# Optimization experiments

Hardware: AMD Instinct MI355X
Metric: run time of the kernel (lower is better)

Reference implementation:

```python
"""Hybrid streaming-encoder trunk: 4 post-norm (DeepNorm) residual layers over a shared
residual stream, interleaving two chunk-causal token mixers.

  layer i uses mixer (i mod 2):
    0 -> A: chunked softmax attention with a learned clipped relative-position bias
            (each frame reads its own 64-frame chunk and the previous 8 chunks)
    1 -> B: forgetting attention (FoX): softmax logits + sum_{s<j<=t} log f_j,
            per-frame causal, swept in 128-query blocks
  Each mixer branch is widened Mamba-block style: its single input projection
  yields q | k | v | z, and the attention output is multiplied by SiLU(z)
  before the output projection. There is no separate channel mixer.
  x <- LayerNorm(alpha * x + mixer(x)),  alpha = (2*DEPTH)^(1/4).

Inputs:  x (BATCH, SEQ, D_MODEL) float32 plus per-layer parameters.
Output:  (BATCH, SEQ, D_MODEL).
"""
import math
import jax, jax.numpy as jnp
from jax import lax

D_MODEL = 1024
BATCH = 8
SEQ = 8192
DEPTH = 4

CHUNK = 64
N_PAST_CHUNKS = 8
N_MIXERS = 2
N_HEADS = 16
HEAD_DIM = 64
MIX_WIDTH = N_HEADS * HEAD_DIM
MAX_REL = 128
Q_BLOCK = 128
N_A_LAYERS = (DEPTH + N_MIXERS - 1) // N_MIXERS
N_B_LAYERS = DEPTH // N_MIXERS
LN_EPS = 1e-5
NEG_INF = -1e30
DEEPNORM_ALPHA = (2.0 * DEPTH) ** 0.25
DEEPNORM_BETA = (8.0 * DEPTH) ** -0.25


def layer_norm(x, g, b):
    xf = x.astype(jnp.float32)
    mu = jnp.mean(xf, axis=-1, keepdims=True)
    var = jnp.mean(jnp.square(xf - mu), axis=-1, keepdims=True)
    y = (xf - mu) * lax.rsqrt(var + LN_EPS) * g.astype(jnp.float32) + b.astype(jnp.float32)
    return y.astype(x.dtype)


def split_heads(t):
    b, s, _ = t.shape
    return t.reshape(b, s, N_HEADS, HEAD_DIM).transpose(0, 2, 1, 3)


def merge_heads(t):
    b, h, s, d = t.shape
    return t.transpose(0, 2, 1, 3).reshape(b, s, h * d)


def chunk_relpos_attention(q, k, v, rel_bias):
    """q,k,v: (B,H,S,dh); rel_bias: (H, 2*MAX_REL+1). Each chunk attends to the
    gathered band of its own chunk plus the N_PAST_CHUNKS previous chunks."""
    b, h, s, d = q.shape
    n_chunks = s // CHUNK
    pad = N_PAST_CHUNKS * CHUNK
    band = (N_PAST_CHUNKS + 1) * CHUNK
    kp = jnp.pad(k, ((0, 0), (0, 0), (pad, 0), (0, 0)))
    vp = jnp.pad(v, ((0, 0), (0, 0), (pad, 0), (0, 0)))
    qi = jnp.arange(CHUNK)[:, None]
    kj = jnp.arange(band)[None, :]
    rel_idx = jnp.clip(qi - kj + pad, -MAX_REL, MAX_REL) + MAX_REL
    bias = rel_bias.astype(jnp.float32)[:, rel_idx]
    scale = 1.0 / math.sqrt(d)

    def one_chunk(c):
        start = c * CHUNK
        qc = lax.dynamic_slice_in_dim(q, start, CHUNK, axis=2)
        kc = lax.dynamic_slice_in_dim(kp, start, band, axis=2)
        vc = lax.dynamic_slice_in_dim(vp, start, band, axis=2)
        logits = jnp.einsum('bhqd,bhkd->bhqk', qc, kc).astype(jnp.float32) * scale + bias
        valid = (start - pad + jnp.arange(band)) >= 0
        logits = jnp.where(valid[None, None, None, :], logits, NEG_INF)
        p = jax.nn.softmax(logits, axis=-1).astype(v.dtype)
        return jnp.einsum('bhqk,bhkd->bhqd', p, vc)

    out = lax.map(one_chunk, jnp.arange(n_chunks))
    return out.transpose(1, 2, 0, 3, 4).reshape(b, h, s, d)


def forgetting_attention(q, k, v, log_f):
    """q,k,v: (B,H,S,dh); log_f: (B,H,S) float32 log forget gates.
    logit[t,s] = q_t.k_s/sqrt(dh) + F[t] - F[s], F = cumsum(log f), s <= t."""
    b, h, s, d = q.shape
    n_blocks = s // Q_BLOCK
    cum_f = jnp.cumsum(log_f, axis=-1)
    q_blocks = q.reshape(b, h, n_blocks, Q_BLOCK, d).transpose(2, 0, 1, 3, 4)
    f_blocks = cum_f.reshape(b, h, n_blocks, Q_BLOCK).transpose(2, 0, 1, 3)
    kpos = jnp.arange(s)
    scale = 1.0 / math.sqrt(d)

    def one_block(args):
        qb, fb, blk = args
        qpos = blk * Q_BLOCK + jnp.arange(Q_BLOCK)
        logits = jnp.einsum('bhqd,bhkd->bhqk', qb, k).astype(jnp.float32) * scale
        logits = logits + fb[..., :, None] - cum_f[..., None, :]
        mask = kpos[None, :] <= qpos[:, None]
        logits = jnp.where(mask[None, None], logits, NEG_INF)
        p = jax.nn.softmax(logits, axis=-1).astype(v.dtype)
        return jnp.einsum('bhqk,bhkd->bhqd', p, v)

    out = lax.map(one_block, (q_blocks, f_blocks, jnp.arange(n_blocks)))
    return out.transpose(1, 2, 0, 3, 4).reshape(b, h, s, d)


def mixer_a(x, w_in, rel_bias, w_out):
    h = x @ w_in
    q, k, v, z = jnp.split(h, 4, axis=-1)
    o = merge_heads(chunk_relpos_attention(split_heads(q), split_heads(k), split_heads(v), rel_bias))
    return (o * jax.nn.silu(z)) @ w_out


def mixer_b(x, w_in, w_f, b_f, w_out):
    h = x @ w_in
    q, k, v, z = jnp.split(h, 4, axis=-1)
    log_f = jax.nn.log_sigmoid((x @ w_f + b_f).astype(jnp.float32))
    log_f = log_f.transpose(0, 2, 1)
    o = merge_heads(forgetting_attention(split_heads(q), split_heads(k), split_heads(v), log_f))
    return (o * jax.nn.silu(z)) @ w_out


def _in_proj(key, n):
    w = jax.random.normal(key, (n, D_MODEL, 4 * MIX_WIDTH), jnp.float32) * D_MODEL ** -0.5
    col_scale = jnp.concatenate([
        jnp.ones((2 * MIX_WIDTH,), jnp.float32),
        jnp.full((MIX_WIDTH,), DEEPNORM_BETA, jnp.float32),
        jnp.ones((MIX_WIDTH,), jnp.float32)])
    return w * col_scale


def _out_proj(key, n):
    return jax.random.normal(key, (n, MIX_WIDTH, D_MODEL), jnp.float32) * (MIX_WIDTH ** -0.5) * DEEPNORM_BETA


def setup_inputs(seed: int = 0) -> dict:
    key = jax.random.key(seed)
    ks = jax.random.split(key, 10)
    x = jax.random.normal(ks[0], (BATCH, SEQ, D_MODEL), jnp.float32)
    w_in_a = _in_proj(ks[1], N_A_LAYERS)
    rel_bias_a = jax.random.normal(ks[2], (N_A_LAYERS, N_HEADS, 2 * MAX_REL + 1), jnp.float32) * 0.1
    w_out_a = _out_proj(ks[3], N_A_LAYERS)
    w_in_b = _in_proj(ks[4], N_B_LAYERS)
    w_f_b = jax.random.normal(ks[5], (N_B_LAYERS, D_MODEL, N_HEADS), jnp.float32) * D_MODEL ** -0.5
    b_f_b = 2.0 + 0.5 * jax.random.normal(ks[6], (N_B_LAYERS, N_HEADS), jnp.float32)
    w_out_b = _out_proj(ks[7], N_B_LAYERS)
    ln_g = 1.0 + 0.05 * jax.random.normal(ks[8], (DEPTH, D_MODEL), jnp.float32)
    ln_b = 0.02 * jax.random.normal(ks[9], (DEPTH, D_MODEL), jnp.float32)
    return {"x": x, "w_in_a": w_in_a, "rel_bias_a": rel_bias_a, "w_out_a": w_out_a,
            "w_in_b": w_in_b, "w_f_b": w_f_b, "b_f_b": b_f_b, "w_out_b": w_out_b,
            "ln_g": ln_g, "ln_b": ln_b}


def reference(x, w_in_a, rel_bias_a, w_out_a, w_in_b, w_f_b, b_f_b, w_out_b, ln_g, ln_b):
    for i in range(DEPTH):
        j = i // N_MIXERS
        if i % N_MIXERS == 0:
            y = mixer_a(x, w_in_a[j], rel_bias_a[j], w_out_a[j])
        else:
            y = mixer_b(x, w_in_b[j], w_f_b[j], b_f_b[j], w_out_b[j])
        x = layer_norm(DEEPNORM_ALPHA * x + y, ln_g[i], ln_b[i])
    return x
```

## Files before the change

kernel.hip:

```cpp
#include <hip/hip_runtime.h>
#include <hip/hip_cooperative_groups.h>
#include <cstdio>
#include <cstdint>
namespace cg = cooperative_groups;

typedef unsigned short bf16_t;
typedef short bf16x8 __attribute__((ext_vector_type(8)));
typedef float f32x4 __attribute__((ext_vector_type(4)));
typedef float f32x16 __attribute__((ext_vector_type(16)));
typedef unsigned u32x4 __attribute__((ext_vector_type(4)));
typedef unsigned u32x2 __attribute__((ext_vector_type(2)));

constexpr int DM = 1024, NB = 8, SEQ = 8192, MTOK = NB * SEQ, NH = 16, DEPTH = 4;
constexpr float LN_EPS = 1e-5f;
constexpr float ALPHA = 1.681792830507429f;
constexpr float LOG2E = 1.4426950408889634f;
constexpr int LDS_PHASE_BYTES = 131072;
constexpr int LDS_BYTES = LDS_PHASE_BYTES + 16;

constexpr size_t WS_XB = 0;
constexpr size_t WS_QKVZ = WS_XB + (size_t)MTOK * 1024 * 2;
constexpr size_t WS_VT = WS_QKVZ + (size_t)MTOK * 4096 * 2;
constexpr size_t WS_G = WS_VT + (size_t)MTOK * 1024 * 2;
constexpr size_t WS_WIN = WS_G + (size_t)MTOK * 1024 * 2;
constexpr size_t WS_WOUT = WS_WIN + (size_t)DEPTH * 4096 * 1024 * 2;
constexpr size_t WS_F = WS_WOUT + (size_t)DEPTH * 1024 * 1024 * 2;
constexpr size_t WS_NRM = WS_F + (size_t)NB * NH * SEQ * 4;
constexpr size_t WS_CTR = WS_NRM + (size_t)2 * 1024 * 128 * 4;
constexpr size_t WS_STATS = WS_CTR + 256;
constexpr size_t WS_XBAR = WS_STATS + (size_t)MTOK * 2 * 4;
constexpr size_t WS_END = WS_XBAR + 16384;

extern __shared__ __attribute__((aligned(16))) unsigned char g_shm[];

struct Params {
    const float* x; const float* w_in_a; const float* rel_bias_a; const float* w_out_a;
    const float* w_in_b; const float* w_f_b; const float* b_f_b; const float* w_out_b;
    const float* ln_g; const float* ln_b;
    float* out; unsigned char* ws;
};

typedef __bf16 bf16x2_t __attribute__((ext_vector_type(2)));
typedef float f32x2_t __attribute__((ext_vector_type(2)));
__device__ __forceinline__ unsigned cvt_pk_bf16(float lo, float hi) { const f32x2_t v = {lo, hi}; const bf16x2_t r = __builtin_convertvector(v, bf16x2_t); return __builtin_bit_cast(unsigned, r); }
__device__ __forceinline__ float ld_coh(const float* p) { return __hip_atomic_load(p, __ATOMIC_RELAXED, __HIP_MEMORY_SCOPE_AGENT); }
template <int CTRL> __device__ __forceinline__ float dpp_f(float v) { return __int_as_float(__builtin_amdgcn_update_dpp(0, __float_as_int(v), CTRL, 0xf, 0xf, false)); }
__device__ __forceinline__ float bf_lo(unsigned u) { return __uint_as_float(u << 16); }
__device__ __forceinline__ float bf_hi(unsigned u) { return __uint_as_float(u & 0xffff0000u); }

#define LAS __attribute__((address_space(3)))
constexpr int BK = 64, HALF = 128, HTB = HALF * BK * 2, GK = 1024;
__device__ __forceinline__ int lds_byte(int r, int c) { const int st = (r >> 4) * 2 + (c >> 5), rr = r & 15, cc = c & 31, ob = rr * 64 + cc * 2; return st * 1024 + (ob ^ (((ob >> 9) & 1) << 5)); }
__device__ __forceinline__ void stage_rc(int b, int& R, int& C) { const int st = b / 1024, sb = b % 1024, swz = sb ^ (((sb >> 9) & 1) << 5); R = (st >> 1) * 16 + swz / 64; C = (st & 1) * 32 + (swz % 64) / 2; }
__device__ __forceinline__ int perm32(int rho) { const int n = rho >> 4, i = rho & 15; return 8 * (i >> 2) + 4 * n + (i & 3); }

__device__ __forceinline__ void tile_map(int L, int nM, int nN, int& pm, int& pn) {
    const int nwg = nM * nN; int wgid = L;
    { const int q = nwg / 8, r = nwg % 8, xcd = wgid % 8, off = wgid / 8; wgid = (xcd < r ? xcd * (q + 1) : r * (q + 1) + (xcd - r) * q) + off; }
    const int nig = 8 * nN, gid = wgid / nig, fm = gid * 8, gsz = (nM - fm) < 8 ? (nM - fm) : 8;
    pm = fm + ((wgid % nig) % gsz); pn = (wgid % nig) / gsz;
}

struct Unit { int pm, pn; };
constexpr size_t TSTEP = (size_t)256 * GK * 2;
struct Sched {
    int mode;
    const char* XB; const char* W; int G, c;
    __device__ __forceinline__ bool next(int i, Unit& u) const {
        if (mode == 1) { const int panel = c + (i >> 2) * G; if (panel >= 256) return false; u.pm = panel; u.pn = i & 3; return true; }
        const long L = (long)i * G + c; if (L >= 4096) return false;
        tile_map((int)L, 256, 16, u.pm, u.pn); return true;
    }
    __device__ __forceinline__ bool vt(const Unit& u) const { return mode == 0 && u.pn >= 8 && u.pn < 12; }
    __device__ __forceinline__ const char* pA(const Unit& u) const { return vt(u) ? W + (size_t)u.pn * TSTEP : XB + (size_t)u.pm * TSTEP; }
    __device__ __forceinline__ const char* pB(const Unit& u) const { return vt(u) ? XB + (size_t)u.pm * TSTEP : W + (size_t)u.pn * TSTEP; }
};
struct Epi {
    int mode; bf16_t* QKVZ; bf16_t* VT; const float* xin; float* of; float* nrm;
    const float* stats; const float* gp; const float* bp;
    __device__ __forceinline__ void operator()(const f32x4 (&acc)[2][2][4][2], const Unit& u, int wr, int wc, int fr, int fq) const {
        if (mode == 0) {
            bf16_t* ob; long ldo;
            if (u.pn >= 8 && u.pn < 12) { ob = VT + ((long)((u.pm >> 5) * 1024 + (u.pn - 8) * 256)) * SEQ + (u.pm & 31) * 256; ldo = SEQ; }
            else { ob = QKVZ + (long)u.pm * 256 * 4096 + u.pn * 256; ldo = 4096; }
            if (nrm && u.pn < 8) {
                const int which = u.pn >> 2, pnl = u.pn & 3;
#pragma unroll
                for (int ai = 0; ai < 2; ++ai)
#pragma unroll
                    for (int bj = 0; bj < 2; ++bj) {
                        float mx = 0.f;
#pragma unroll
                        for (int m = 0; m < 4; ++m) {
                            const f32x4 v0 = acc[ai][bj][m][0], v1 = acc[ai][bj][m][1];
                            float s = (v0[0] * v0[0] + v0[1] * v0[1]) + (v0[2] * v0[2] + v0[3] * v0[3]) + (v1[0] * v1[0] + v1[1] * v1[1]) + (v1[2] * v1[2] + v1[3] * v1[3]);
                            s += __shfl_xor(s, 16); s += __shfl_xor(s, 32);
                            mx = fmaxf(mx, s);
                        }
                        mx = fmaxf(mx, dpp_f<0xB1>(mx)); mx = fmaxf(mx, dpp_f<0x4E>(mx)); mx = fmaxf(mx, dpp_f<0x141>(mx)); mx = fmaxf(mx, dpp_f<0x140>(mx));
                        if (fr == 0 && fq == 0) nrm[((long)which * 1024 + (u.pm * 4 + 2 * ai + wr)) * 32 + pnl * 8 + 4 * bj + wc] = mx * 1.02f;
                    }
            }
#pragma unroll
            for (int ai = 0; ai < 2; ++ai)
#pragma unroll
                for (int m = 0; m < 4; ++m) {
                    bf16_t* rp = ob + (long)(ai * HALF + wr * 64 + m * 16 + fr) * ldo + wc * 32 + fq * 8;
#pragma unroll
                    for (int bj = 0; bj < 2; ++bj) {
                        const f32x4 v0 = acc[ai][bj][m][0], v1 = acc[ai][bj][m][1];
                        u32x4 w; w.x = cvt_pk_bf16(v0[0], v0[1]); w.y = cvt_pk_bf16(v0[2], v0[3]); w.z = cvt_pk_bf16(v1[0], v1[1]); w.w = cvt_pk_bf16(v1[2], v1[3]);
                        *(u32x4*)(rp + bj * HALF) = w;
                    }
                }
        } else {
            const long o = (long)u.pm * 256 * 1024 + u.pn * 256;
            f32x4 gv[2][2], bv[2][2];
#pragma unroll
            for (int bj = 0; bj < 2; ++bj)
#pragma unroll
                for (int n = 0; n < 2; ++n) {
                    gv[bj][n] = (f32x4){1.f, 1.f, 1.f, 1.f}; bv[bj][n] = (f32x4){0.f, 0.f, 0.f, 0.f};
                    if (stats) { gv[bj][n] = *(const f32x4*)(gp + u.pn * 256 + wc * 32 + fq * 8 + bj * HALF + n * 4); bv[bj][n] = *(const f32x4*)(bp + u.pn * 256 + wc * 32 + fq * 8 + bj * HALF + n * 4); }
                }
#pragma unroll
            for (int ai = 0; ai < 2; ++ai)
#pragma unroll
                for (int m = 0; m < 4; ++m) {
                    const int row = u.pm * 256 + ai * HALF + wr * 64 + m * 16 + fr;
                    const long ro = o + (long)(ai * HALF + wr * 64 + m * 16 + fr) * 1024 + wc * 32 + fq * 8;
                    float mu = 0.f, rs = 1.f;
                    if (stats) { mu = stats[2 * row]; rs = stats[2 * row + 1]; }
#pragma unroll
                    for (int bj = 0; bj < 2; ++bj)
#pragma unroll
                        for (int n = 0; n < 2; ++n) {
                            f32x4 xv = *(const f32x4*)(xin + ro + bj * HALF + n * 4);
                            if (stats) xv = (xv - mu) * rs * gv[bj][n] + bv[bj][n];
                            const f32x4 r = xv * ALPHA + acc[ai][bj][m][n];
                            *(f32x4*)(of + ro + bj * HALF + n * 4) = r;
                        }
                }
        }
    }
};

__device__ __forceinline__ void gemm_phase(LAS unsigned char* lds, const Sched& S, const Epi& E) {
    int tid = threadIdx.x; asm volatile("" : "+v"(tid));
    const int wid = __builtin_amdgcn_readfirstlane(tid >> 6), lane = tid & 63, wr = wid >> 2, wc = wid & 3, fr = lane & 15, fq = lane >> 4;
    constexpr int K = GK, nt = K / BK;
    unsigned voffA[2], voffB[2];
#pragma unroll
    for (int i = 0; i < 2; ++i) { int R, C; stage_rc(tid * 16 + i * 8192, R, C); const int Rb = (R & ~31) + perm32(R & 31);
        voffA[i] = (unsigned)(R * K + C) * 2u; voffB[i] = (unsigned)(Rb * K + C) * 2u; }
    constexpr size_t kstep = (size_t)(BK * 2);
    constexpr size_t hstep = (size_t)HALF * K * 2;
    const unsigned ldsw = (unsigned)wid * 1024u;
    const int aoff = lds_byte(wr * 64 + fr, fq * 8), boff = lds_byte(wc * 32 + fr, fq * 8);
#define PG8_SA(b, h) (((b) * 2 + (h)) * HTB)
#define PG8_SB(b, h) ((4 + (b) * 2 + (h)) * HTB)
#define PG8_STAGE(bufoff, gbase, voff) do { _Pragma("unroll") for (int _i = 0; _i < 2; ++_i) \
        __builtin_amdgcn_global_load_lds((const unsigned*)((const char*)(gbase) + (voff)[_i]), (LAS unsigned*)(lds + (bufoff) + ldsw + _i * 8192), 16, 0, 0); } while (0)
#define PG8_LDA(dst, b, h) do { _Pragma("unroll") for (int m = 0; m < 4; ++m) _Pragma("unroll") for (int k = 0; k < 2; ++k) dst[m][k] = *(const LAS bf16x8*)(lds + PG8_SA(b, h) + aoff + m * 2048 + k * 1024); } while (0)
#define PG8_LDB(dst, b, h) do { _Pragma("unroll") for (int n = 0; n < 2; ++n) _Pragma("unroll") for (int k = 0; k < 2; ++k) dst[n][k] = *(const LAS bf16x8*)(lds + PG8_SB(b, h) + boff + n * 2048 + k * 1024); } while (0)
#define PG8_MMA(ai, bj, At, Bt) do { __builtin_amdgcn_s_setprio(1); _Pragma("unroll") for (int m = 0; m < 4; ++m) _Pragma("unroll") for (int n = 0; n < 2; ++n) _Pragma("unroll") for (int k = 0; k < 2; ++k) \
        acc[ai][bj][m][n] = __builtin_amdgcn_mfma_f32_16x16x32_bf16(Bt[n][k], At[m][k], acc[ai][bj][m][n], 0, 0, 0); __builtin_amdgcn_s_setprio(0); } while (0)
#define PG8_WAIT_V(n) asm volatile("s_waitcnt vmcnt(" #n ")" ::: "memory")
#define PG8_WAIT_L(n) asm volatile("s_waitcnt lgkmcnt(" #n ")" ::: "memory")
#define PG8_BAR __builtin_amdgcn_s_barrier()
#define PG8_SCHED __builtin_amdgcn_sched_barrier(0)
    Unit cur, nxt; int ui = 0;
    if (!S.next(0, cur)) return;
    f32x4 acc[2][2][4][2];
#pragma unroll
    for (int a = 0; a < 2; ++a)
#pragma unroll
        for (int b = 0; b < 2; ++b)
#pragma unroll
            for (int m = 0; m < 4; ++m)
#pragma unroll
                for (int n = 0; n < 2; ++n) acc[a][b][m][n] = (f32x4){0.f, 0.f, 0.f, 0.f};
    bf16x8 At[4][2], B0[2][2], B1[2][2];
    const char* cA = S.pA(cur); const char* cB = S.pB(cur);
    PG8_STAGE(PG8_SB(0, 0), cB, voffB); PG8_STAGE(PG8_SB(0, 1), cB + hstep, voffB); PG8_STAGE(PG8_SA(0, 0), cA, voffA); PG8_STAGE(PG8_SA(0, 1), cA + hstep, voffA);
    if (wr == 1) PG8_BAR;
    PG8_WAIT_V(2); PG8_BAR;
    PG8_STAGE(PG8_SB(1, 0), cB + kstep, voffB); PG8_STAGE(PG8_SA(1, 0), cA + kstep, voffA); PG8_STAGE(PG8_SB(1, 1), cB + hstep + kstep, voffB);
    PG8_WAIT_V(6); PG8_BAR;
    for (;;) {
        const bool has_next = S.next(ui + 1, nxt);
        const char* nA = has_next ? S.pA(nxt) : cA; const char* nB = has_next ? S.pB(nxt) : cB;
        for (int t = 0; t < nt; t += 2) {
            const bool last = (t == nt - 2);
            const char* a1 = cA + (size_t)(t + 1) * kstep;
            const char* a2 = last ? nA : cA + (size_t)(t + 2) * kstep; const char* b2 = last ? nB : cB + (size_t)(t + 2) * kstep;
            const char* a3 = a2 + kstep; const char* b3 = b2 + kstep;
            PG8_LDB(B0, 0, 0); PG8_LDB(B1, 0, 1); PG8_SCHED; PG8_LDA(At, 0, 0); PG8_STAGE(PG8_SA(1, 1), a1 + hstep, voffA);
            PG8_WAIT_V(8); PG8_WAIT_L(0); PG8_BAR; PG8_MMA(0, 0, At, B0); PG8_MMA(0, 1, At, B1); PG8_BAR; PG8_SCHED;
            PG8_LDA(At, 0, 1); PG8_STAGE(PG8_SB(0, 0), b2, voffB); PG8_STAGE(PG8_SB(0, 1), b2 + hstep, voffB); PG8_STAGE(PG8_SA(0, 0), a2, voffA);
            PG8_WAIT_V(8); PG8_WAIT_L(0); PG8_BAR; PG8_MMA(1, 0, At, B0); PG8_MMA(1, 1, At, B1); PG8_BAR; PG8_SCHED;
            PG8_LDB(B0, 1, 0); PG8_LDB(B1, 1, 1); PG8_SCHED; PG8_LDA(At, 1, 0); PG8_STAGE(PG8_SA(0, 1), a2 + hstep, voffA);
            PG8_WAIT_V(8); PG8_WAIT_L(0); PG8_BAR; PG8_MMA(0, 0, At, B0); PG8_MMA(0, 1, At, B1); PG8_BAR; PG8_SCHED;
            PG8_LDA(At, 1, 1); PG8_STAGE(PG8_SB(1, 0), b3, voffB); PG8_STAGE(PG8_SB(1, 1), b3 + hstep, voffB); PG8_STAGE(PG8_SA(1, 0), a3, voffA);
            PG8_WAIT_V(8); PG8_WAIT_L(0); PG8_BAR; PG8_MMA(1, 0, At, B0); PG8_MMA(1, 1, At, B1); PG8_BAR; PG8_SCHED;
        }
        if (wr == 0) PG8_BAR;
        E(acc, cur, wr, wc, fr, fq);
        if (!has_next) break;
#pragma unroll
        for (int a = 0; a < 2; ++a)
#pragma unroll
            for (int b = 0; b < 2; ++b)
#pragma unroll
                for (int m = 0; m < 4; ++m)
#pragma unroll
                    for (int n = 0; n < 2; ++n) acc[a][b][m][n] = (f32x4){0.f, 0.f, 0.f, 0.f};
        cur = nxt; cA = nA; cB = nB; ++ui;
        if (wr == 1) PG8_BAR;
    }
    PG8_WAIT_V(0);
    PG8_BAR;
#undef PG8_SA
#undef PG8_SB
#undef PG8_STAGE
#undef PG8_LDA
#undef PG8_LDB
#undef PG8_MMA
}

constexpr int KROW = 144, VROW = 136;
constexpr int L_KB = 0, L_VB = 2 * 64 * KROW, L_FB = L_VB + 2 * 64 * VROW, L_RELB = L_FB + 512, L_OST = L_RELB + 1280, L_UW = L_OST + 8 * 32 * KROW, L_ATT_END = L_UW + 8 * 128 * 4;
static_assert(L_ATT_END <= LDS_PHASE_BYTES, "lds");
constexpr float TH_DEFER = 8.0f;
constexpr float PRUNE_NAT = 40.0f;

template <int MODE>
__device__ __forceinline__ void attn_unit(const bf16_t* __restrict__ QKVZ, const bf16_t* __restrict__ VT, const float* __restrict__ aux,
                                          bf16_t* __restrict__ G, int b, int h, int qb, int jlo, const float* __restrict__ nrm) {
    unsigned char* lds = g_shm;
    int tid = threadIdx.x; asm volatile("" : "+v"(tid));
    const int w = tid >> 6, lane = tid & 63, q = lane & 31, hh = lane >> 5;
    const int r0 = qb * 256 + w * 32, t = r0 + q;
    const int jhi = qb * 4 + 3, cw = qb * 4 + (w >> 1);
    const int lrow = tid >> 3, lch = tid & 7;
    const bf16_t* kbase = QKVZ + ((long)(b * SEQ + lrow)) * 4096 + 1024 + h * 64 + lch * 8;
    const bf16_t* vbase = VT + ((long)((b * NH + h) * 64 + lrow)) * SEQ + lch * 8;
    const float* fbase = aux + (long)(b * NH + h) * SEQ;
    constexpr float SC = 0.125f * LOG2E;

    __syncthreads();
    bf16x8 qf[4];
    {
        const bf16_t* qp = QKVZ + ((long)(b * SEQ + t)) * 4096 + h * 64 + hh * 8;
#pragma unroll
        for (int ks = 0; ks < 4; ++ks) qf[ks] = *(const bf16x8*)(qp + ks * 16);
    }
    float Ft = 0.f;
    if (MODE == 1) Ft = fbase[t] * LOG2E;
    u32x4 k0r, v0r, k1r, v1r, k2r, v2r; float f0r = 0.f, f1r = 0.f, f2r = 0.f;
    k0r = *(const u32x4*)(kbase + (long)jhi * 64 * 4096);       v0r = *(const u32x4*)(vbase + jhi * 64);
    k1r = *(const u32x4*)(kbase + (long)(jhi - 1) * 64 * 4096); v1r = *(const u32x4*)(vbase + (jhi - 1) * 64);
    k2r = *(const u32x4*)(kbase + (long)(jhi - 2) * 64 * 4096); v2r = *(const u32x4*)(vbase + (jhi - 2) * 64);
    if (MODE == 1) { if (tid < 64) { f0r = fbase[jhi * 64 + tid]; f1r = fbase[(jhi - 1) * 64 + tid]; f2r = fbase[(jhi - 2) * 64 + tid]; } }
    u32x4 zpre[4];
#pragma unroll
    for (int i = 0; i < 4; ++i) zpre[i] = *(const u32x4*)(QKVZ + (long)(b * SEQ + r0 + (lane >> 3) + 8 * i) * 4096 + 3072 + h * 64 + (lane & 7) * 8);
    if (MODE == 1) {
        int* JL = (int*)(lds + L_RELB);
        const float* NQ = nrm + ((long)(b * 128)) * 32 + 2 * h;
        const float* NK = nrm + ((long)(1024 + b * 128)) * 32 + 2 * h;
        float Qa = 0.f, Qb = 0.f, Bd = 0.f;
#pragma unroll
        for (int i = 0; i < 4; ++i) { Qa = fmaxf(Qa, sqrtf(ld_coh(NQ + (4 * qb + i) * 32))); Qb = fmaxf(Qb, sqrtf(ld_coh(NQ + (4 * qb + i) * 32 + 1))); }
#pragma unroll
        for (int i = 0; i < 4; ++i) Bd = fmaxf(Bd, Qa * sqrtf(ld_coh(NK + (4 * qb + i) * 32)) + Qb * sqrtf(ld_coh(NK + (4 * qb + i) * 32 + 1)));
        if (tid == 0) *JL = 4 * qb;
        __syncthreads();
        if (tid < 4 * qb) {
            const float Bj = Qa * sqrtf(ld_coh(NK + tid * 32)) + Qb * sqrtf(ld_coh(NK + tid * 32 + 1));
            const float Dj = ld_coh(fbase + 256 * qb) - ld_coh(fbase + 64 * tid + 63);
            if (!((Bj + Bd) * 0.125f + Dj < -PRUNE_NAT)) atomicMin(JL, tid);
        }
        __syncthreads();
        jlo = *JL;
        float* UW = (float*)(lds + L_UW) + w * 128;
        const float qa = sqrtf(ld_coh(NQ + cw * 32)), qbb = sqrtf(ld_coh(NQ + cw * 32 + 1));
        const float Fr0 = ld_coh(fbase + r0);
        for (int jr = lane; jr < cw - jlo; jr += 64) {
            const int j = jlo + jr;
            const float ka = sqrtf(ld_coh(NK + j * 32)), kb = sqrtf(ld_coh(NK + j * 32 + 1));
            UW[jr] = (qa * ka + qbb * kb) * SC + (Fr0 - ld_coh(fbase + 64 * j + 63)) * LOG2E;
        }
    }
    if (MODE == 0) { if (tid < 288) { int rl = 192 - tid; rl = rl < -128 ? -128 : (rl > 128 ? 128 : rl); ((float*)(lds + L_RELB))[tid] = aux[h * 257 + rl + 128] * LOG2E; } }

    f32x16 O0, O1;
#pragma unroll
    for (int i = 0; i < 16; ++i) { O0[i] = 0.f; O1[i] = 0.f; }
    float m_run = 0.f, l_run = 0.f, m_min = -1e30f;
    bool first = true;

    auto LOADT = [&](u32x4& kr, u32x4& vr, float& fr_, int jj) __attribute__((always_inline)) {
        if (jj >= jlo) {
            kr = *(const u32x4*)(kbase + (long)jj * 64 * 4096);
            vr = *(const u32x4*)(vbase + jj * 64);
            if (MODE == 1) { if (tid < 64) fr_ = fbase[jj * 64 + tid]; }
        }
    };
    auto STEP = [&](u32x4& kreg, u32x4& vreg, float& freg, int j) __attribute__((always_inline)) {
        const int buf = (jhi - j) & 1;
        unsigned char* KB = lds + L_KB + buf * 64 * KROW;
        unsigned char* VB = lds + L_VB + buf * 64 * VROW;
        float* FB = (float*)(lds + L_FB + buf * 256);
        *(u32x4*)(KB + lrow * KROW + lch * 16) = kreg;
        *(u32x2*)(VB + lrow * VROW + lch * 16) = (u32x2){vreg.x, vreg.y};
        *(u32x2*)(VB + lrow * VROW + lch * 16 + 8) = (u32x2){vreg.z, vreg.w};
        if (MODE == 1) { if (tid < 64) FB[tid] = freg * LOG2E; }
        __syncthreads();
        LOADT(kreg, vreg, freg, j - 3);
        bool active;
        if (MODE == 0) active = (j >= cw - 8 && j <= cw);
        else {
            active = (j <= cw);
            if (j < cw) { const float ub = ((const float*)(lds + L_UW))[w * 128 + (j - jlo)]; if (ub - m_min < -PRUNE_NAT * LOG2E) active = false; }
        }
        if (active) {
            f32x16 s0, s1;
#pragma unroll
            for (int i = 0; i < 16; ++i) { s0[i] = 0.f; s1[i] = 0.f; }
#pragma unroll
            for (int ks = 0; ks < 4; ++ks) {
                const bf16x8 k0 = *(const bf16x8*)(KB + q * KROW + (16 * ks + 8 * hh) * 2);
                const bf16x8 k1 = *(const bf16x8*)(KB + (32 + q) * KROW + (16 * ks + 8 * hh) * 2);
                s0 = __builtin_amdgcn_mfma_f32_32x32x16_bf16(k0, qf[ks], s0, 0, 0, 0);
                s1 = __builtin_amdgcn_mfma_f32_32x32x16_bf16(k1, qf[ks], s1, 0, 0, 0);
            }
            if (MODE == 0) {
                const float* RB = (const float*)(lds + L_RELB);
                if (r0 - (64 * j + 63) >= 128) {
                    const float cb = RB[64] - m_run;
#pragma unroll
                    for (int i = 0; i < 16; ++i) { s0[i] = s0[i] * SC + cb; s1[i] = s1[i] * SC + cb; }
                } else {
                    const float* Rp = RB + (192 - (t - 64 * j - 4 * hh));
#pragma unroll
                    for (int i = 0; i < 16; ++i) {
                        s0[i] = s0[i] * SC + (Rp[(i & 3) + 8 * (i >> 2)] - m_run);
                        s1[i] = s1[i] * SC + (Rp[(i & 3) + 8 * (i >> 2) + 32] - m_run);
                    }
                }
            } else {
                const bool diag = (j == cw);
                const float base = Ft - m_run;
#pragma unroll
                for (int g = 0; g < 4; ++g) {
                    const f32x4 f0 = *(const f32x4*)(FB + 8 * g + 4 * hh);
                    const f32x4 f1 = *(const f32x4*)(FB + 32 + 8 * g + 4 * hh);
#pragma unroll
                    for (int e = 0; e < 4; ++e) {
                        const int i = 4 * g + e;
                        float x0 = s0[i] * SC + (base - f0[e]);
                        float x1 = s1[i] * SC + (base - f1[e]);
                        if (diag) {
                            const int sp = 64 * j + 8 * g + 4 * hh + e;
                            if (sp > t) x0 = -1e30f;
                            if (sp + 32 > t) x1 = -1e30f;
                        }
                        s0[i] = x0; s1[i] = x1;
                    }
                }
            }
            float mx = s0[0];
#pragma unroll
            for (int i = 1; i < 16; ++i) mx = fmaxf(mx, s0[i]);
#pragma unroll
            for (int i = 0; i < 16; ++i) mx = fmaxf(mx, s1[i]);
            if (first || __any(mx > TH_DEFER)) {
                mx = fmaxf(mx, __shfl_xor(mx, 32));
                float d;
                if (first) { d = mx; }
                else {
                    d = fmaxf(mx, 0.f);
                    const float al = __builtin_amdgcn_exp2f(-d);
                    l_run *= al;
#pragma unroll
                    for (int i = 0; i < 16; ++i) { O0[i] *= al; O1[i] *= al; }
                }
                m_run += d;
#pragma unroll
                for (int i = 0; i < 16; ++i) { s0[i] -= d; s1[i] -= d; }
                first = false;
                if (MODE == 1) {
                    float mm = m_run;
#pragma unroll
                    for (int o = 32; o >= 1; o >>= 1) mm = fminf(mm, __shfl_xor(mm, o));
                    m_min = mm;
                }
            }
            float ps = 0.f;
#pragma unroll
            for (int i = 0; i < 16; ++i) { s0[i] = __builtin_amdgcn_exp2f(s0[i]); s1[i] = __builtin_amdgcn_exp2f(s1[i]); ps += s0[i] + s1[i]; }
            l_run += ps;
#pragma unroll
            for (int s = 0; s < 4; ++s) {
                u32x4 pw;
                if (s < 2) { pw.x = cvt_pk_bf16(s0[8 * s + 0], s0[8 * s + 1]); pw.y = cvt_pk_bf16(s0[8 * s + 2], s0[8 * s + 3]); pw.z = cvt_pk_bf16(s0[8 * s + 4], s0[8 * s + 5]); pw.w = cvt_pk_bf16(s0[8 * s + 6], s0[8 * s + 7]); }
                else { const int sp = s - 2; pw.x = cvt_pk_bf16(s1[8 * sp + 0], s1[8 * sp + 1]); pw.y = cvt_pk_bf16(s1[8 * sp + 2], s1[8 * sp + 3]); pw.z = cvt_pk_bf16(s1[8 * sp + 4], s1[8 * sp + 5]); pw.w = cvt_pk_bf16(s1[8 * sp + 6], s1[8 * sp + 7]); }
                const bf16x8 pf = __builtin_bit_cast(bf16x8, pw);
                {
                    const u32x2 lo = *(const u32x2*)(VB + q * VROW + (16 * s + 4 * hh) * 2);
                    const u32x2 hi = *(const u32x2*)(VB + q * VROW + (16 * s + 8 + 4 * hh) * 2);
                    const bf16x8 vf = __builtin_bit_cast(bf16x8, ((u32x4){lo.x, lo.y, hi.x, hi.y}));
                    O0 = __builtin_amdgcn_mfma_f32_32x32x16_bf16(vf, pf, O0, 0, 0, 0);
                }
                {
                    const u32x2 lo = *(const u32x2*)(VB + (32 + q) * VROW + (16 * s + 4 * hh) * 2);
                    const u32x2 hi = *(const u32x2*)(VB + (32 + q) * VROW + (16 * s + 8 + 4 * hh) * 2);
                    const bf16x8 vf = __builtin_bit_cast(bf16x8, ((u32x4){lo.x, lo.y, hi.x, hi.y}));
                    O1 = __builtin_amdgcn_mfma_f32_32x32x16_bf16(vf, pf, O1, 0, 0, 0);
                }
            }
        }
    };
    for (int j = jhi; j >= jlo; j -= 3) {
        STEP(k0r, v0r, f0r, j);
        if (j - 1 >= jlo) STEP(k1r, v1r, f1r, j - 1);
        if (j - 2 >= jlo) STEP(k2r, v2r, f2r, j - 2);
    }
    const float lt = l_run + __shfl_xor(l_run, 32);
    const float inv = 1.0f / lt;
    unsigned char* OST = lds + L_OST + w * 32 * KROW;
#pragma unroll
    for (int g = 0; g < 4; ++g) {
        u32x2 w0, w1;
        w0.x = cvt_pk_bf16(O0[4 * g + 0] * inv, O0[4 * g + 1] * inv); w0.y = cvt_pk_bf16(O0[4 * g + 2] * inv, O0[4 * g + 3] * inv);
        w1.x = cvt_pk_bf16(O1[4 * g + 0] * inv, O1[4 * g + 1] * inv); w1.y = cvt_pk_bf16(O1[4 * g + 2] * inv, O1[4 * g + 3] * inv);
        *(u32x2*)(OST + q * KROW + (8 * g + 4 * hh) * 2) = w0;
        *(u32x2*)(OST + q * KROW + (32 + 8 * g + 4 * hh) * 2) = w1;
    }
    __syncthreads();
#pragma unroll
    for (int i = 0; i < 4; ++i) {
        const int row = (lane >> 3) + 8 * i, ch = lane & 7;
        const u32x4 o8 = *(const u32x4*)(OST + row * KROW + ch * 16);
        const long tok = (long)(b * SEQ + r0 + row);
        const u32x4 z8 = zpre[i];
        u32x4 r8;
#pragma unroll
        for (int e = 0; e < 4; ++e) {
            const unsigned ou = o8[e], zu = z8[e];
            const float z0 = bf_lo(zu), z1 = bf_hi(zu);
            const float g0 = bf_lo(ou) * z0 / (1.0f + __expf(-z0));
            const float g1 = bf_hi(ou) * z1 / (1.0f + __expf(-z1));
            r8[e] = cvt_pk_bf16(g0, g1);
        }
        *(u32x4*)(G + tok * 1024 + h * 64 + ch * 8) = r8;
    }
}

__device__ __forceinline__ void transpose_w(const float* __restrict__ src, int N, bf16_t* __restrict__ dst, int tile) {
    float* T = (float*)g_shm;
    int tid = threadIdx.x; asm volatile("" : "+v"(tid));
    const int ntn = N / 64, kt = tile / ntn, ntl = tile % ntn, k0 = kt * 64, n0 = ntl * 64;
    __syncthreads();
#pragma unroll
    for (int e = 0; e < 8; ++e) { const int idx = tid + 512 * e, kk = idx >> 6, nn = idx & 63; T[kk * 65 + nn] = src[(long)(k0 + kk) * N + n0 + nn]; }
    __syncthreads();
#pragma unroll
    for (int e = 0; e < 4; ++e) { const int idx = tid + 512 * e, nn = idx >> 5, kp = idx & 31;
        *(unsigned*)(dst + (long)(n0 + nn) * 1024 + k0 + 2 * kp) = cvt_pk_bf16(T[(2 * kp) * 65 + nn], T[(2 * kp + 1) * 65 + nn]); }
}

__device__ __forceinline__ float log_sigmoid(float z) { return fminf(z, 0.f) - log1pf(expf(-fabsf(z))); }

__device__ __forceinline__ void ln_phase(float* __restrict__ io, bf16_t* __restrict__ XB, const float* __restrict__ g, const float* __restrict__ bta,
                                         const float* __restrict__ wf, const float* __restrict__ bf, float* __restrict__ LOGF,
                                         float* __restrict__ stats, const bool write_x) {
    int tid = threadIdx.x; asm volatile("" : "+v"(tid));
    const int w = tid >> 6, lane = tid & 63;
    f32x4* WF = (f32x4*)g_shm;
    if (wf) {
        __syncthreads();
        for (int idx = tid; idx < 4096; idx += 512) {
            const int ln = idx & 63, hq = (idx >> 6) & 3, ie = idx >> 8, k = 4 * (ln + 64 * (ie >> 2)) + (ie & 3);
            WF[idx] = *(const f32x4*)(wf + k * 16 + 4 * hq);
        }
        __syncthreads();
    }
    f32x4 gv[4], bv[4];
#pragma unroll
    for (int i = 0; i < 4; ++i) { gv[i] = *(const f32x4*)(g + 4 * (lane + 64 * i)); bv[i] = *(const f32x4*)(bta + 4 * (lane + 64 * i)); }
    const int G_ = gridDim.x, c_ = blockIdx.x;
    const int nri = (c_ < 256) ? ((256 - c_ + G_ - 1) / G_) * 32 : 0;
    auto row_of = [&](int ri) __attribute__((always_inline)) { return (c_ + (ri >> 5) * G_) * 256 + w + 8 * (ri & 31); };
    f32x4 nv[4];
    if (nri > 0) {
        const int row = row_of(0);
#pragma unroll
        for (int i = 0; i < 4; ++i) nv[i] = *(const f32x4*)(io + (long)row * 1024 + 4 * (lane + 64 * i));
    }
    for (int ri = 0; ri < nri; ++ri) {
        const int row = row_of(ri);
        float* rp = io + (long)row * 1024;
        f32x4 v[4];
#pragma unroll
        for (int i = 0; i < 4; ++i) v[i] = nv[i];
        if (ri + 1 < nri) {
            const int nrow = row_of(ri + 1);
#pragma unroll
            for (int i = 0; i < 4; ++i) nv[i] = *(const f32x4*)(io + (long)nrow * 1024 + 4 * (lane + 64 * i));
        }
        float s = 0.f;
#pragma unroll
        for (int i = 0; i < 4; ++i) s += (v[i][0] + v[i][1]) + (v[i][2] + v[i][3]);
#pragma unroll
        for (int o = 32; o >= 1; o >>= 1) s += __shfl_xor(s, o);
        const float mu = s * (1.0f / 1024.0f);
        float qs = 0.f;
#pragma unroll
        for (int i = 0; i < 4; ++i) { v[i] = v[i] - mu; qs += (v[i][0] * v[i][0] + v[i][1] * v[i][1]) + (v[i][2] * v[i][2] + v[i][3] * v[i][3]); }
#pragma unroll
        for (int o = 32; o >= 1; o >>= 1) qs += __shfl_xor(qs, o);
        const float rstd = 1.0f / sqrtf(qs * (1.0f / 1024.0f) + LN_EPS);
        if (!write_x && lane == 0) { stats[2 * row] = mu; stats[2 * row + 1] = rstd; }
#pragma unroll
        for (int i = 0; i < 4; ++i) {
            v[i] = v[i] * rstd * gv[i] + bv[i];
            if (write_x) *(f32x4*)(rp + 4 * (lane + 64 * i)) = v[i];
            if (XB) { u32x2 pk; pk.x = cvt_pk_bf16(v[i][0], v[i][1]); pk.y = cvt_pk_bf16(v[i][2], v[i][3]);
                *(u32x2*)(XB + (long)row * 1024 + 4 * (lane + 64 * i)) = pk; }
        }
        if (wf) {
            float a[16];
#pragma unroll
            for (int c = 0; c < 16; ++c) a[c] = 0.f;
#pragma unroll
            for (int i = 0; i < 4; ++i)
#pragma unroll
                for (int e = 0; e < 4; ++e) {
                    const float xv = v[i][e];
#pragma unroll
                    for (int hq = 0; hq < 4; ++hq) {
                        const f32x4 w4 = WF[((i * 4 + e) * 4 + hq) * 64 + lane];
                        a[4 * hq + 0] += xv * w4[0]; a[4 * hq + 1] += xv * w4[1]; a[4 * hq + 2] += xv * w4[2]; a[4 * hq + 3] += xv * w4[3];
                    }
                }
#pragma unroll
            for (int i = 0; i < 8; ++i) { const bool up = (lane & 32) != 0; const float send = up ? a[i] : a[i + 8], keep = up ? a[i + 8] : a[i]; a[i] = keep + __shfl_xor(send, 32); }
#pragma unroll
            for (int i = 0; i < 4; ++i) { const bool up = (lane & 16) != 0; const float send = up ? a[i] : a[i + 4], keep = up ? a[i + 4] : a[i]; a[i] = keep + __shfl_xor(send, 16); }
#pragma unroll
            for (int i = 0; i < 2; ++i) { const bool up = (lane & 8) != 0; const float send = up ? a[i] : a[i + 2], keep = up ? a[i + 2] : a[i]; a[i] = keep + __shfl_xor(send, 8); }
            { const bool up = (lane & 4) != 0; const float send = up ? a[0] : a[1], keep = up ? a[1] : a[0]; a[0] = keep + __shfl_xor(send, 4); }
            a[0] += __shfl_xor(a[0], 2); a[0] += __shfl_xor(a[0], 1);
            if ((lane & 3) == 0) {
                const int hd = ((lane >> 5) & 1) * 8 + ((lane >> 4) & 1) * 4 + ((lane >> 3) & 1) * 2 + ((lane >> 2) & 1);
                const int bb = row / SEQ, ss = row % SEQ;
                LOGF[((long)(bb * NH + hd)) * SEQ + ss] = log_sigmoid(a[0] + bf[hd]);
            }
        }
    }
}

__device__ __forceinline__ void scan_phase(float* __restrict__ F) {
    float* red = (float*)g_shm;
    int tid = threadIdx.x; asm volatile("" : "+v"(tid));
    const int w = tid >> 6, lane = tid & 63;
    for (int bh = blockIdx.x; bh < NB * NH; bh += gridDim.x) {
        float* p = F + (long)bh * SEQ + tid * 16;
        f32x4 v[4];
#pragma unroll
        for (int i = 0; i < 4; ++i) v[i] = *(const f32x4*)(p + 4 * i);
        float run = 0.f;
#pragma unroll
        for (int i = 0; i < 4; ++i)
#pragma unroll
            for (int e = 0; e < 4; ++e) { run += v[i][e]; v[i][e] = run; }
        float inc = run;
#pragma unroll
        for (int o = 1; o < 64; o <<= 1) { const float y = __shfl_up(inc, o); if (lane >= o) inc += y; }
        __syncthreads();
        if (lane == 63) red[w] = inc;
        __syncthreads();
        float base = inc - run;
        for (int ww = 0; ww < w; ++ww) base += red[ww];
#pragma unroll
        for (int i = 0; i < 4; ++i) { v[i] = v[i] + base; *(f32x4*)(p + 4 * i) = v[i]; }
    }
}

#define XB_TMO      128
#define XB_XCNT(j)  (256  + 64 * (j))
#define XB_XSUB(j)  (1280 + 64 * (j))
#define XB_XGEN(j)  (2304 + 64 * (j))
#define XB_TOP      3328
#define XB_TOPGEN   3392
#define XCD_BAR_WORDS 3456
#define XB_SPIN_CAP (1u << 18)
__device__ __forceinline__ unsigned xb_ld(unsigned* p)              { return __hip_atomic_load(p, __ATOMIC_RELAXED, __HIP_MEMORY_SCOPE_AGENT); }
__device__ __forceinline__ unsigned xb_add(unsigned* p, unsigned v) { return __hip_atomic_fetch_add(p, v, __ATOMIC_RELAXED, __HIP_MEMORY_SCOPE_AGENT); }
__device__ __forceinline__ unsigned xb_xcc_id() { return (unsigned)__builtin_amdgcn_s_getreg((3 << 11) | 20) & 0xFu; }
#define XB_SPIN(cond, bar) do { unsigned _sp = 0; while (cond) { __builtin_amdgcn_s_sleep(1); \
    if ((++_sp & 255u) == 0u) { if (xb_ld(&(bar)[XB_TMO])) break; if (_sp > XB_SPIN_CAP) { atomicAdd(&(bar)[XB_TMO], 1u); break; } } } } while (0)
struct XcdBarrier { unsigned* bar; unsigned x; volatile LAS unsigned* st; };
__device__ __forceinline__ XcdBarrier xcd_barrier_post(unsigned* bar, volatile LAS unsigned* st) {
    XcdBarrier b; b.bar = bar; b.x = xb_xcc_id(); b.st = st;
    if (threadIdx.x == 0) (void)xb_add(&bar[XB_XCNT(b.x)], 1u);
    return b;
}
__device__ __forceinline__ void xcd_barrier_complete(unsigned* bar, unsigned x, unsigned& nloc, unsigned& nx) {
    const unsigned G = gridDim.x * gridDim.y * gridDim.z;
    unsigned sum, cnt, mine, sp = 0u;
    for (;;) {
        sum = 0u; cnt = 0u; mine = 0u;
#pragma unroll
        for (unsigned j = 0; j < 16; ++j) { const unsigned c = xb_ld(&bar[XB_XCNT(j)]); sum += c; cnt += (c > 0u) ? 1u : 0u; mine = (j == x) ? c : mine; }
        if (sum == G) break;
        __builtin_amdgcn_s_sleep(1);
        if ((++sp & 255u) == 0u) { if (xb_ld(&bar[XB_TMO])) break; if (sp > XB_SPIN_CAP) { atomicAdd(&bar[XB_TMO], 1u); break; } }
    }
    nloc = mine > 0u ? mine : 1u; nx = cnt > 0u ? cnt : 1u;
}
__device__ __forceinline__ void xcd_barrier(const XcdBarrier& b) {
    asm volatile("s_waitcnt vmcnt(0)" ::: "memory");
    __syncthreads();
    if (threadIdx.x == 0) {
        unsigned* bar = b.bar;
        __builtin_amdgcn_s_waitcnt(0);
        unsigned nloc = b.st[0], nx = b.st[1];
        if (nloc == 0u) { xcd_barrier_complete(bar, b.x, nloc, nx); b.st[0] = nloc; b.st[1] = nx; }
        const unsigned old = xb_add(&bar[XB_XSUB(b.x)], 1u);
        const unsigned gen = old / nloc;
        if (old + 1u == (gen + 1u) * nloc) {
            __builtin_amdgcn_fence(__ATOMIC_RELEASE, "agent");
            asm volatile("s_waitcnt vmcnt(0)" ::: "memory");
            const unsigned og = xb_add(&bar[XB_TOP], 1u);
            const unsigned tg = og / nx;
            if (og + 1u == (tg + 1u) * nx) xb_add(&bar[XB_TOPGEN], 1u);
            else XB_SPIN(xb_ld(&bar[XB_TOPGEN]) == tg, bar);
            __builtin_amdgcn_fence(__ATOMIC_ACQUIRE, "agent");
            xb_add(&bar[XB_XGEN(b.x)], 1u);
            asm volatile("s_waitcnt vmcnt(0)" ::: "memory");
        } else {
            XB_SPIN(xb_ld(&bar[XB_XGEN(b.x)]) == gen, bar);
            __builtin_amdgcn_fence(__ATOMIC_ACQUIRE, "agent");
            asm volatile("s_waitcnt vmcnt(0)" ::: "memory");
        }
    }
    __syncthreads();
}

__device__ __forceinline__ void grid_bar(unsigned* ctr, unsigned target) {
    __syncthreads();
    if (threadIdx.x == 0) {
        __builtin_amdgcn_fence(__ATOMIC_RELEASE, "agent");
        __hip_atomic_fetch_add(ctr, 1u, __ATOMIC_RELAXED, __HIP_MEMORY_SCOPE_AGENT);
        while (__hip_atomic_load(ctr, __ATOMIC_RELAXED, __HIP_MEMORY_SCOPE_AGENT) < target) __builtin_amdgcn_s_sleep(4);
        __builtin_amdgcn_fence(__ATOMIC_ACQUIRE, "agent");
    }
    __syncthreads();
}

__global__ void __launch_bounds__(512, 2) fwd_megakernel(Params p) {
    cg::grid_group grid = cg::this_grid();
    bf16_t* XB = (bf16_t*)(p.ws + WS_XB);
    bf16_t* QKVZ = (bf16_t*)(p.ws + WS_QKVZ);
    bf16_t* VT = (bf16_t*)(p.ws + WS_VT);
    bf16_t* G = (bf16_t*)(p.ws + WS_G);
    bf16_t* WIN = (bf16_t*)(p.ws + WS_WIN);
    bf16_t* WOUT = (bf16_t*)(p.ws + WS_WOUT);
    float* F = (float*)(p.ws + WS_F);
    float* NRM = (float*)(p.ws + WS_NRM);
    unsigned* CTR = (unsigned*)(p.ws + WS_CTR);
    float* STATS = (float*)(p.ws + WS_STATS);
    unsigned bar_gen = 0;
#define GRID_BAR() xcd_barrier(xbar)
    const int tid = threadIdx.x;
    LAS unsigned char* lds = (LAS unsigned char*)g_shm;

    unsigned* XBAR = (unsigned*)(p.ws + WS_XBAR);
    volatile LAS unsigned* xb_st = (volatile LAS unsigned*)((LAS unsigned char*)g_shm + LDS_PHASE_BYTES);
    if (tid == 0) { xb_st[0] = 0u; xb_st[1] = 0u; }
    if (blockIdx.x == 0) { for (int u = tid; u < XCD_BAR_WORDS; u += 512) __hip_atomic_store(XBAR + u, 0u, __ATOMIC_RELAXED, __HIP_MEMORY_SCOPE_AGENT); }
    __syncthreads();
    {
        const long nvec = (long)MTOK * 1024 / 8;
#pragma unroll 4
        for (long i = (long)blockIdx.x * 512 + tid; i < nvec; i += (long)gridDim.x * 512) {
            const f32x4 a = *(const f32x4*)(p.x + i * 8), c = *(const f32x4*)(p.x + i * 8 + 4);
            u32x4 o; o.x = cvt_pk_bf16(a[0], a[1]); o.y = cvt_pk_bf16(a[2], a[3]); o.z = cvt_pk_bf16(c[0], c[1]); o.w = cvt_pk_bf16(c[2], c[3]);
            *(u32x4*)(XB + i * 8) = o;
        }
        for (int u = blockIdx.x; u < DEPTH * 1280; u += gridDim.x) {
            const int l = u / 1280, tl = u % 1280;
            if (tl < 1024) {
                const float* src = ((l & 1) ? p.w_in_b : p.w_in_a) + (long)(l >> 1) * 1024 * 4096;
                transpose_w(src, 4096, WIN + (long)l * 4096 * 1024, tl);
            } else {
                const float* src = ((l & 1) ? p.w_out_b : p.w_out_a) + (long)(l >> 1) * 1024 * 1024;
                transpose_w(src, 1024, WOUT + (long)l * 1024 * 1024, tl - 1024);
            }
        }
    }
    grid.sync();
    const XcdBarrier xbar = xcd_barrier_post(XBAR, xb_st);

#pragma unroll 1
    for (int layer = 0; layer < DEPTH; ++layer) {
        const bool isB = (layer & 1) != 0;
        const bf16_t* Wi = WIN + (long)layer * 4096 * 1024;
        const bf16_t* Wo = WOUT + (long)layer * 1024 * 1024;
        if (isB) scan_phase(F);
        {
            Sched S; S.mode = 0; S.XB = (const char*)XB; S.W = (const char*)Wi; S.G = gridDim.x; S.c = blockIdx.x;
            Epi E; E.mode = 0; E.QKVZ = QKVZ; E.VT = VT; E.xin = nullptr; E.of = nullptr; E.nrm = isB ? NRM : nullptr; E.stats = nullptr; E.gp = nullptr; E.bp = nullptr;
            __syncthreads();
            gemm_phase(lds, S, E);
        }
        GRID_BAR();
        for (int u = blockIdx.x; u < 4096; u += gridDim.x) {
            const int c = u & 255, i = u >> 8;
            int qb = c >> 3;
            if (isB && (i & 1)) qb = 31 - qb;
            const int b = c & 7, h = i;
            if (!isB) attn_unit<0>(QKVZ, VT, p.rel_bias_a + (long)(layer >> 1) * NH * 257, G, b, h, qb, (qb * 4 - 8) > 0 ? (qb * 4 - 8) : 0, nullptr);
            else attn_unit<1>(QKVZ, VT, F, G, b, h, qb, 0, NRM);
        }
        GRID_BAR();
        {
            Sched S; S.mode = 1; S.XB = (const char*)G; S.W = (const char*)Wo; S.G = gridDim.x; S.c = blockIdx.x;
            Epi E; E.mode = 1; E.QKVZ = nullptr; E.VT = nullptr; E.xin = (layer == 0) ? p.x : p.out; E.of = p.out; E.nrm = nullptr;
            E.stats = (layer == 0) ? nullptr : STATS; E.gp = p.ln_g + (layer > 0 ? layer - 1 : 0) * 1024; E.bp = p.ln_b + (layer > 0 ? layer - 1 : 0) * 1024;
            __syncthreads();
            gemm_phase(lds, S, E);
        }
        __syncthreads();
        {
            const bool nextB = (layer + 1 < DEPTH) && ((layer + 1) & 1);
            const int jn = (layer + 1) >> 1;
            ln_phase(p.out, (layer + 1 < DEPTH) ? XB : nullptr, p.ln_g + layer * 1024, p.ln_b + layer * 1024,
                     nextB ? p.w_f_b + (long)jn * 1024 * 16 : nullptr, nextB ? p.b_f_b + jn * 16 : nullptr, F, STATS, layer + 1 == DEPTH);
        }
        if (layer + 1 < DEPTH) GRID_BAR();
    }
}

extern "C" void kernel_launch(void* const* d_in, const int* in_sizes, int n_in, void* d_out, int out_size, void* d_ws, size_t ws_size, hipStream_t stream) {
    static int grid_blocks = 0;
    if (grid_blocks == 0) {
        if (ws_size < WS_END) { fprintf(stderr, "kernel_launch: workspace too small (%zu < %zu)\n", ws_size, (size_t)WS_END); grid_blocks = -1; return; }
        int dev = 0, cus = 0, per_cu = 0;
        hipGetDevice(&dev);
        hipDeviceGetAttribute(&cus, hipDeviceAttributeMultiprocessorCount, dev);
        hipFuncSetAttribute((const void*)fwd_megakernel, hipFuncAttributeMaxDynamicSharedMemorySize, LDS_BYTES);
        hipOccupancyMaxActiveBlocksPerMultiprocessor(&per_cu, (const void*)fwd_megakernel, 512, LDS_BYTES);
        if (per_cu < 1) { fprintf(stderr, "kernel_launch: occupancy query says %d blocks per CU\n", per_cu); per_cu = 1; }
        grid_blocks = cus * 1;
        (void)hipGetLastError();
    }
    if (grid_blocks < 0) return;
    Params p{};
    p.x = (const float*)d_in[0]; p.w_in_a = (const float*)d_in[1]; p.rel_bias_a = (const float*)d_in[2]; p.w_out_a = (const float*)d_in[3];
    p.w_in_b = (const float*)d_in[4]; p.w_f_b = (const float*)d_in[5]; p.b_f_b = (const float*)d_in[6]; p.w_out_b = (const float*)d_in[7];
    p.ln_g = (const float*)d_in[8]; p.ln_b = (const float*)d_in[9];
    p.out = (float*)d_out; p.ws = (unsigned char*)d_ws;
    void* args[] = {&p};
    hipError_t e = hipLaunchCooperativeKernel((const void*)fwd_megakernel, dim3(grid_blocks), dim3(512), args, LDS_BYTES, stream);
    if (e != hipSuccess) fprintf(stderr, "cooperative launch failed: %s (grid %d)\n", hipGetErrorString(e), grid_blocks);
}
```

Measured before the change: 5.377 ms.

## Stage two K/V tiles per barrier with four LDS slots in attention loop

The attention key loop now writes two 64-key K/V tiles into LDS per iteration and issues one __syncthreads for the pair, instead of one barrier per tile. LDS buffering grows from two to four slots so the next pair can be written while the previous pair may still be read. The register prefetch depth drops from three tiles to two. The aim is to halve block-wide barriers and let each wave run more MFMA work between them, at the cost of more LDS per block and less global-load lookahead.

```diff
diff --git a/kernel.hip b/kernel.hip
--- a/kernel.hip
+++ b/kernel.hip
@@ -229,7 +229,7 @@
 }
 
 constexpr int KROW = 144, VROW = 136;
-constexpr int L_KB = 0, L_VB = 2 * 64 * KROW, L_FB = L_VB + 2 * 64 * VROW, L_RELB = L_FB + 512, L_OST = L_RELB + 1280, L_UW = L_OST + 8 * 32 * KROW, L_ATT_END = L_UW + 8 * 128 * 4;
+constexpr int L_KB = 0, L_VB = 4 * 64 * KROW, L_FB = L_VB + 4 * 64 * VROW, L_RELB = L_FB + 1024, L_OST = L_RELB + 1280, L_UW = L_OST + 8 * 32 * KROW, L_ATT_END = L_UW + 8 * 128 * 4;
 static_assert(L_ATT_END <= LDS_PHASE_BYTES, "lds");
 constexpr float TH_DEFER = 8.0f;
 constexpr float PRUNE_NAT = 40.0f;
@@ -257,11 +257,10 @@
     }
     float Ft = 0.f;
     if (MODE == 1) Ft = fbase[t] * LOG2E;
-    u32x4 k0r, v0r, k1r, v1r, k2r, v2r; float f0r = 0.f, f1r = 0.f, f2r = 0.f;
+    u32x4 k0r, v0r, k1r, v1r; float f0r = 0.f, f1r = 0.f;
     k0r = *(const u32x4*)(kbase + (long)jhi * 64 * 4096);       v0r = *(const u32x4*)(vbase + jhi * 64);
     k1r = *(const u32x4*)(kbase + (long)(jhi - 1) * 64 * 4096); v1r = *(const u32x4*)(vbase + (jhi - 1) * 64);
-    k2r = *(const u32x4*)(kbase + (long)(jhi - 2) * 64 * 4096); v2r = *(const u32x4*)(vbase + (jhi - 2) * 64);
-    if (MODE == 1) { if (tid < 64) { f0r = fbase[jhi * 64 + tid]; f1r = fbase[(jhi - 1) * 64 + tid]; f2r = fbase[(jhi - 2) * 64 + tid]; } }
+    if (MODE == 1) { if (tid < 64) { f0r = fbase[jhi * 64 + tid]; f1r = fbase[(jhi - 1) * 64 + tid]; } }
     u32x4 zpre[4];
 #pragma unroll
     for (int i = 0; i < 4; ++i) zpre[i] = *(const u32x4*)(QKVZ + (long)(b * SEQ + r0 + (lane >> 3) + 8 * i) * 4096 + 3072 + h * 64 + (lane & 7) * 8);
@@ -307,17 +306,18 @@
             if (MODE == 1) { if (tid < 64) fr_ = fbase[jj * 64 + tid]; }
         }
     };
-    auto STEP = [&](u32x4& kreg, u32x4& vreg, float& freg, int j) __attribute__((always_inline)) {
-        const int buf = (jhi - j) & 1;
-        unsigned char* KB = lds + L_KB + buf * 64 * KROW;
-        unsigned char* VB = lds + L_VB + buf * 64 * VROW;
-        float* FB = (float*)(lds + L_FB + buf * 256);
-        *(u32x4*)(KB + lrow * KROW + lch * 16) = kreg;
-        *(u32x2*)(VB + lrow * VROW + lch * 16) = (u32x2){vreg.x, vreg.y};
-        *(u32x2*)(VB + lrow * VROW + lch * 16 + 8) = (u32x2){vreg.z, vreg.w};
-        if (MODE == 1) { if (tid < 64) FB[tid] = freg * LOG2E; }
-        __syncthreads();
-        LOADT(kreg, vreg, freg, j - 3);
+    auto STAGE = [&](const u32x4& kreg, const u32x4& vreg, const float freg, int slot) __attribute__((always_inline)) {
+        unsigned char* KBw = lds + L_KB + slot * 64 * KROW;
+        unsigned char* VBw = lds + L_VB + slot * 64 * VROW;
+        *(u32x4*)(KBw + lrow * KROW + lch * 16) = kreg;
+        *(u32x2*)(VBw + lrow * VROW + lch * 16) = (u32x2){vreg.x, vreg.y};
+        *(u32x2*)(VBw + lrow * VROW + lch * 16 + 8) = (u32x2){vreg.z, vreg.w};
+        if (MODE == 1) { if (tid < 64) ((float*)(lds + L_FB + slot * 256))[tid] = freg * LOG2E; }
+    };
+    auto STEP = [&](int j, int slot) __attribute__((always_inline)) {
+        unsigned char* KB = lds + L_KB + slot * 64 * KROW;
+        unsigned char* VB = lds + L_VB + slot * 64 * VROW;
+        float* FB = (float*)(lds + L_FB + slot * 256);
         bool active;
         if (MODE == 0) active = (j >= cw - 8 && j <= cw);
         else {
@@ -422,10 +422,16 @@
             }
         }
     };
-    for (int j = jhi; j >= jlo; j -= 3) {
-        STEP(k0r, v0r, f0r, j);
-        if (j - 1 >= jlo) STEP(k1r, v1r, f1r, j - 1);
-        if (j - 2 >= jlo) STEP(k2r, v2r, f2r, j - 2);
+    for (int j = jhi; j >= jlo; j -= 2) {
+        const int base = (((jhi - j) >> 1) & 1) * 2;
+        const bool two = (j - 1 >= jlo);
+        STAGE(k0r, v0r, f0r, base);
+        if (two) STAGE(k1r, v1r, f1r, base + 1);
+        __syncthreads();
+        LOADT(k0r, v0r, f0r, j - 2);
+        LOADT(k1r, v1r, f1r, j - 3);
+        STEP(j, base);
+        if (two) STEP(j - 1, base + 1);
     }
     const float lt = l_run + __shfl_xor(l_run, 32);
     const float inv = 1.0f / lt;
```

Result: no change. 5.321 ms (-1.1%).
